# Kernel optimization log

Hardware: AMD Instinct MI355X
Metric: run time of the kernel (lower is better)

## Reference

```python
import jax, jax.numpy as jnp
from jax import lax
import numpy as np

D_MODEL = 1024
BATCH = 4
SEQ = 8192
DEPTH = 2

HEAD_DIM = 64
ROPE_THETA = 10000.0
GRID_W = 64
EPS = 1e-6
NEG_INF = -1e30

A_HEADS = 8
A_KV_HEADS = 2
A_BLOCK = 128

LRU_WIDTH = 512
LRU_BLOCKS = 8
LRU_BLOCK_W = LRU_WIDTH // LRU_BLOCKS
LRU_C = 8.0
CONV_W = 4
CONV_LEFT = 2

C_HEADS = 8
C_KV_HEADS = 2
C_HALF_WINDOW = 128
C_BLOCK = 128

D_PATTERNS = ((128, 1), (512, 4), (2048, 16))
D_GROUPS = 3
D_HEADS = 4
D_BLOCK = 64

N_BRANCH = 4
MLP_HIDDEN = 4 * D_MODEL

IN_SIZES = (
    A_HEADS * HEAD_DIM, A_KV_HEADS * HEAD_DIM, A_KV_HEADS * HEAD_DIM,
    LRU_WIDTH, LRU_WIDTH,
    C_HEADS * HEAD_DIM, C_KV_HEADS * HEAD_DIM, C_KV_HEADS * HEAD_DIM,
    D_GROUPS * D_HEADS * HEAD_DIM, D_GROUPS * D_HEADS * HEAD_DIM, D_GROUPS * D_HEADS * HEAD_DIM,
    N_BRANCH * D_MODEL,
)
N_IN = sum(IN_SIZES)


def rmsnorm(x, g):
    xf = x.astype(jnp.float32)
    y = xf * lax.rsqrt(jnp.mean(xf * xf, axis=-1, keepdims=True) + EPS) * g.astype(jnp.float32)
    return y.astype(x.dtype)


def rope_tables(pos, dim):
    inv = ROPE_THETA ** (-jnp.arange(0, dim, 2, dtype=jnp.float32) / dim)
    ang = pos.astype(jnp.float32)[:, None] * inv[None, :]
    return jnp.cos(ang), jnp.sin(ang)


def apply_rotary(x, cos, sin):
    half = x.shape[-1] // 2
    xf = x.astype(jnp.float32)
    x1, x2 = xf[..., :half], xf[..., half:]
    c, s = cos[:, None, :], sin[:, None, :]
    return jnp.concatenate([x1 * c - x2 * s, x2 * c + x1 * s], axis=-1).astype(x.dtype)


def axial_rotary(x, row_cs, col_cs):
    h = x.shape[-1] // 2
    return jnp.concatenate([apply_rotary(x[..., :h], *row_cs), apply_rotary(x[..., h:], *col_cs)], axis=-1)


def dense_block_attention(q, k, v, block):
    b, s, hk, g, hd = q.shape
    nb = s // block
    qb = jnp.moveaxis(q.reshape(b, nb, block, hk, g, hd), 1, 0)

    def one_block(qblk):
        sc = jnp.einsum('bqhgd,bkhd->bhgqk', qblk, k).astype(jnp.float32) * (hd ** -0.5)
        p = jax.nn.softmax(sc, axis=-1)
        return jnp.einsum('bhgqk,bkhd->bqhgd', p.astype(v.dtype), v)

    o = lax.map(one_block, qb)
    return jnp.moveaxis(o, 0, 1).reshape(b, s, hk * g * hd)


def banded_attention(q, k, v, half_window, block, sink=None):
    b, L, hk, g, hd = q.shape
    nb = -(-L // block)
    lp = nb * block
    nw = -(-half_window // block)
    q = jnp.pad(q, ((0, 0), (0, lp - L), (0, 0), (0, 0), (0, 0)))
    pad_k = ((0, 0), (nw * block, lp - L + nw * block), (0, 0), (0, 0))
    kb = jnp.pad(k, pad_k).reshape(b, nb + 2 * nw, block, hk, hd)
    vb = jnp.pad(v, pad_k).reshape(b, nb + 2 * nw, block, hk, hd)
    kw = jnp.concatenate([kb[:, j:j + nb] for j in range(2 * nw + 1)], axis=2)
    vw = jnp.concatenate([vb[:, j:j + nb] for j in range(2 * nw + 1)], axis=2)
    qb = q.reshape(b, nb, block, hk, g, hd)
    sc = jnp.einsum('bnqhgd,bnkhd->bnhgqk', qb, kw).astype(jnp.float32) * (hd ** -0.5)
    qpos = jnp.arange(nb)[:, None] * block + jnp.arange(block)[None, :]
    kpos = (jnp.arange(nb)[:, None] - nw) * block + jnp.arange((2 * nw + 1) * block)[None, :]
    rel = kpos[:, None, :] - qpos[:, :, None]
    valid = (jnp.abs(rel) <= half_window) & (kpos[:, None, :] >= 0) & (kpos[:, None, :] < L)
    sc = jnp.where(valid[None, :, None, None], sc, NEG_INF)
    m = jnp.max(sc, axis=-1)
    if sink is not None:
        sink_b = sink.astype(jnp.float32).reshape(hk, g)[None, None, :, :, None]
        m = jnp.maximum(m, sink_b)
    p = jnp.exp(sc - m[..., None])
    l = jnp.sum(p, axis=-1)
    if sink is not None:
        l = l + jnp.exp(sink_b - m)
    o = jnp.einsum('bnhgqk,bnkhd->bnqhgd', p.astype(v.dtype), vw).astype(jnp.float32)
    l_t = jnp.transpose(l, (0, 1, 4, 2, 3))
    lse = jnp.transpose(m, (0, 1, 4, 2, 3)) + jnp.log(l_t)
    o = (o / l_t[..., None]).reshape(b, lp, hk, g, hd)[:, :L].astype(v.dtype)
    return o, lse.reshape(b, lp, hk, g)[:, :L]


def mixer_a(q, k, v, qk_g, row_cs, col_cs):
    b, s = q.shape[:2]
    q = rmsnorm(q.reshape(b, s, A_HEADS, HEAD_DIM), qk_g[0])
    k = rmsnorm(k.reshape(b, s, A_KV_HEADS, HEAD_DIM), qk_g[1])
    v = v.reshape(b, s, A_KV_HEADS, HEAD_DIM)
    q = axial_rotary(q, row_cs, col_cs).reshape(b, s, A_KV_HEADS, A_HEADS // A_KV_HEADS, HEAD_DIM)
    k = axial_rotary(k, row_cs, col_cs)
    return dense_block_attention(q, k, v, A_BLOCK)


def rg_lru_scan(xc, gate_w, gate_b, lam, reverse):
    b, s, w = xc.shape
    xh = xc.reshape(b, s, LRU_BLOCKS, LRU_BLOCK_W)
    gl = jnp.einsum('bsnc,gncd->gbsnd', xh, gate_w.astype(jnp.float32)).reshape(2, b, s, w)
    gl = gl + gate_b.astype(jnp.float32)[:, None, None, :]
    r = jax.nn.sigmoid(gl[0])
    i = jax.nn.sigmoid(gl[1])
    log_a = -LRU_C * r * jax.nn.softplus(-lam.astype(jnp.float32))
    a = jnp.exp(log_a)
    u = jnp.sqrt(-jnp.expm1(2.0 * log_a)) * (i * xc)

    def combine(e1, e2):
        a1, b1 = e1
        a2, b2 = e2
        return a1 * a2, a2 * b1 + b2

    _, h = lax.associative_scan(combine, (a, u), axis=1, reverse=reverse)
    return h


def mixer_b(xb, yb, conv_w, conv_b, gate_w, gate_b, lam):
    s = xb.shape[1]
    xf = xb.astype(jnp.float32)
    xp = jnp.pad(xf, ((0, 0), (CONV_LEFT, CONV_W - 1 - CONV_LEFT), (0, 0)))
    xc = sum(xp[:, j:j + s] * conv_w[j].astype(jnp.float32) for j in range(CONV_W)) + conv_b.astype(jnp.float32)
    h = rg_lru_scan(xc, gate_w[0], gate_b[0], lam[0], False) + rg_lru_scan(xc, gate_w[1], gate_b[1], lam[1], True)
    return (h * jax.nn.gelu(yb.astype(jnp.float32))).astype(xb.dtype)


def mixer_c(q, k, v, sink, cs):
    b, s = q.shape[:2]
    q = apply_rotary(q.reshape(b, s, C_HEADS, HEAD_DIM), *cs).reshape(b, s, C_KV_HEADS, C_HEADS // C_KV_HEADS, HEAD_DIM)
    k = apply_rotary(k.reshape(b, s, C_KV_HEADS, HEAD_DIM), *cs)
    v = v.reshape(b, s, C_KV_HEADS, HEAD_DIM)
    o, _ = banded_attention(q, k, v, C_HALF_WINDOW, C_BLOCK, sink)
    return o.reshape(b, s, C_HEADS * HEAD_DIM)


def mixer_d(q, k, v, cs):
    b, s = q.shape[:2]
    n_h = D_GROUPS * D_HEADS
    q = apply_rotary(q.reshape(b, s, n_h, HEAD_DIM), *cs).reshape(b, s, D_GROUPS, D_HEADS, HEAD_DIM)
    k = apply_rotary(k.reshape(b, s, n_h, HEAD_DIM), *cs).reshape(b, s, D_GROUPS, D_HEADS, HEAD_DIM)
    v = v.reshape(b, s, D_GROUPS, D_HEADS, HEAD_DIM)
    outs, lses = [], []
    for gi, (window, dil) in enumerate(D_PATTERNS):
        L = s // dil

        def to_residue(t):
            t = t[:, :, gi].reshape(b, L, dil, D_HEADS, HEAD_DIM)
            return jnp.transpose(t, (0, 2, 1, 3, 4)).reshape(b * dil, L, D_HEADS, HEAD_DIM)

        o, lse = banded_attention(to_residue(q)[:, :, :, None, :], to_residue(k), to_residue(v),
                                  window // (2 * dil), D_BLOCK)
        o = jnp.transpose(o.reshape(b, dil, L, D_HEADS, HEAD_DIM), (0, 2, 1, 3, 4)).reshape(b, s, D_HEADS, HEAD_DIM)
        lse = jnp.transpose(lse.reshape(b, dil, L, D_HEADS), (0, 2, 1, 3)).reshape(b, s, D_HEADS)
        outs.append(o.astype(jnp.float32))
        lses.append(lse)
    wts = jax.nn.softmax(jnp.stack(lses, axis=0), axis=0)
    out = jnp.sum(wts[..., None] * jnp.stack(outs, axis=0), axis=0)
    return out.reshape(b, s, D_HEADS * HEAD_DIM).astype(q.dtype)


def setup_inputs(seed: int = 0) -> dict:
    key = jax.random.key(seed)
    ks = jax.random.split(key, 20)
    f32 = jnp.float32

    def nrm(k, shape, scale):
        return jax.random.normal(k, shape, f32) * scale

    a0 = jax.random.uniform(ks[9], (DEPTH, 2, LRU_WIDTH), f32, 0.9, 0.999)
    p = a0 ** (1.0 / LRU_C)
    lru_lambda = jnp.log(p) - jnp.log1p(-p)
    return {
        "x": nrm(ks[0], (BATCH, SEQ, D_MODEL), 1.0),
        "norm_mix_g": 1.0 + nrm(ks[1], (DEPTH, D_MODEL), 0.02),
        "w_in": nrm(ks[2], (DEPTH, D_MODEL, N_IN), D_MODEL ** -0.5),
        "gate_bias": nrm(ks[3], (DEPTH, N_BRANCH, D_MODEL), 0.02),
        "qk_norm_g": 1.0 + nrm(ks[4], (DEPTH, 2, HEAD_DIM), 0.02),
        "conv_w": nrm(ks[5], (DEPTH, CONV_W, LRU_WIDTH), CONV_W ** -0.5),
        "conv_b": nrm(ks[6], (DEPTH, LRU_WIDTH), 0.02),
        "lru_gate_w": nrm(ks[7], (DEPTH, 2, 2, LRU_BLOCKS, LRU_BLOCK_W, LRU_BLOCK_W), LRU_BLOCK_W ** -0.5),
        "lru_gate_b": nrm(ks[8], (DEPTH, 2, 2, LRU_WIDTH), 0.02),
        "lru_lambda": lru_lambda,
        "sink_logit": nrm(ks[10], (DEPTH, C_HEADS), 1.0),
        "w_proj_a": nrm(ks[11], (DEPTH, A_HEADS * HEAD_DIM, D_MODEL), (A_HEADS * HEAD_DIM) ** -0.5),
        "w_proj_b": nrm(ks[12], (DEPTH, LRU_WIDTH, D_MODEL), LRU_WIDTH ** -0.5),
        "w_proj_c": nrm(ks[13], (DEPTH, C_HEADS * HEAD_DIM, D_MODEL), (C_HEADS * HEAD_DIM) ** -0.5),
        "w_proj_d": nrm(ks[14], (DEPTH, D_HEADS * HEAD_DIM, D_MODEL), (D_HEADS * HEAD_DIM) ** -0.5),
        "w_out": nrm(ks[15], (DEPTH, D_MODEL, D_MODEL), D_MODEL ** -0.5),
        "norm_mlp_g": 1.0 + nrm(ks[16], (DEPTH, D_MODEL), 0.02),
        "w_mlp1": nrm(ks[17], (DEPTH, D_MODEL, MLP_HIDDEN), D_MODEL ** -0.5),
        "w_mlp2": nrm(ks[18], (DEPTH, MLP_HIDDEN, D_MODEL), MLP_HIDDEN ** -0.5),
        "norm_final_g": 1.0 + nrm(ks[19], (D_MODEL,), 0.02),
    }
# ... rest of the reference not shown
```

## Files before the change

kernel.hip:

```cpp
#include <hip/hip_runtime.h>
#include <hip/hip_cooperative_groups.h>
#include <hip/hip_bf16.h>
#include <cstdio>
#include <cstdint>
#include <cmath>
namespace cg = cooperative_groups;
namespace pg8 {
#define PG8_LAS __attribute__((address_space(3)))
typedef unsigned short bf16_t;
typedef short bf16x8 __attribute__((ext_vector_type(8)));
typedef float f32x4 __attribute__((ext_vector_type(4)));
typedef unsigned u32x4 __attribute__((ext_vector_type(4)));
constexpr int BM = 256, BK = 64, HALF = 128, HTB = HALF * BK * 2  , STAGE_BYTES = 8 * HTB, NXCD = 8, WGM = 8;

__host__ __device__ __forceinline__ int lds_byte(int r, int c) { const int st = (r >> 4) * 2 + (c >> 5), rr = r & 15, cc = c & 31, ob = rr * 64 + cc * 2; return st * 1024 + (ob ^ (((ob >> 9) & 1) << 5)); }
__host__ __device__ __forceinline__ void stage_rc(int b, int& R, int& C) { const int st = b / 1024, sb = b % 1024, swz = sb ^ (((sb >> 9) & 1) << 5); R = (st >> 1) * 16 + swz / 64; C = (st & 1) * 32 + (swz % 64) / 2; }
__host__ __device__ __forceinline__ int perm32(int rho) { const int n = rho >> 4, i = rho & 15; return 8 * (i >> 2) + 4 * n + (i & 3); }

struct Unit { int pm, pn, br; };
struct Gemm { const bf16_t* A; const bf16_t* Bt; int M, N, K, lda, ldb; };

struct StaticOrder {
    int nM, nN, nwg, G, c;
    __host__ __device__ void init(int M, int N, int G_, int c_) { nM = M / BM; nN = N / BM; nwg = nM * nN; G = G_; c = c_; }
// ... 16 lines not shown
    unsigned a0, a1, a2, a3, b1, b2, b3;
    __host__ __device__ bool next(int i, Unit& u) const { const bool ok = StaticOrder::next(i >> 2, u); u.br = i & 3; return ok; }
    __device__ __forceinline__ size_t aoff(const Unit& u) const { return u.br == 0 ? a0 : u.br == 1 ? a1 : u.br == 2 ? a2 : a3; }
    __device__ __forceinline__ size_t boff(const Unit& u) const { return u.br == 0 ? 0u : u.br == 1 ? b1 : u.br == 2 ? b2 : b3; }
    __device__ __forceinline__ int ntiles(const Unit& u, int) const { return u.br == 3 ? 4 : 8; }
};

__device__ __forceinline__ unsigned cvt_pk_bf16(float lo, float hi) { unsigned r; asm volatile("v_cvt_pk_bf16_f32 %0, %1, %2" : "=v"(r) : "v"(lo), "v"(hi)); return r; }
typedef float f32x2 __attribute__((ext_vector_type(2)));
__device__ __forceinline__ float sigm(float x) { return __builtin_amdgcn_rcpf(1.f + __builtin_amdgcn_exp2f(-1.4426950408889634f * x)); }
__device__ __forceinline__ float sg2(float z2) { return __builtin_amdgcn_rcpf(1.f + __builtin_amdgcn_exp2f(z2)); }
__device__ __forceinline__ float bflo(unsigned w) { return __uint_as_float(w << 16); }
__device__ __forceinline__ float bfhi(unsigned w) { return __uint_as_float(w & 0xffff0000u); }
typedef unsigned u32x2 __attribute__((ext_vector_type(2)));
constexpr int NPROJ = 4864, NGATE = 4096, NGT0 = NPROJ / 256;

struct EpiProj {
    static constexpr bool PERM = true, AFTER_DRAIN = false, PREFETCH = false;
    bf16_t* P;
    __device__ __forceinline__ void operator()(const f32x4 (&acc)[2][2][4][2], const Unit& u, int wr, int wc, int fr, int fq) const {
        const int row0 = u.pm * BM + wr * 64 + fr; const int col0 = u.pn * BM + wc * 32 + 8 * fq;
#pragma unroll
        for (int ai = 0; ai < 2; ++ai)
#pragma unroll
            for (int m = 0; m < 4; ++m) { bf16_t* rowp = P + (size_t)(row0 + ai * HALF + m * 16) * NPROJ + col0;
#pragma unroll
                for (int bj = 0; bj < 2; ++bj) { const f32x4 v0 = acc[ai][bj][m][0], v1 = acc[ai][bj][m][1];
                    u32x4 w; w.x = cvt_pk_bf16(v0[0], v0[1]); w.y = cvt_pk_bf16(v0[2], v0[3]); w.z = cvt_pk_bf16(v1[0], v1[1]); w.w = cvt_pk_bf16(v1[2], v1[3]);
                    *(u32x4*)(rowp + bj * HALF) = w; } }
    }
};
struct EpiGate {
    static constexpr bool PERM = true, AFTER_DRAIN = false, PREFETCH = true;
    unsigned char* Gt; const float* gbias; const float* rs; float sc;
    __device__ __forceinline__ void prefetch(const Unit& u, int wr, int fr, float (&pre)[8]) const {
#pragma unroll
        for (int i = 0; i < 8; ++i) pre[i] = rs[u.pm * BM + wr * 64 + fr + (i >> 2) * HALF + (i & 3) * 16];
    }
    __device__ __forceinline__ void operator()(const f32x4 (&acc)[2][2][4][2], const Unit& u, int wr, int wc, int fr, int fq, const float (&pre)[8]) const {
        typedef int v4i_ __attribute__((ext_vector_type(4)));
        const int row0 = u.pm * BM + wr * 64 + fr; const int g0 = u.pn * BM + wc * 32 + 8 * fq;
        f32x4 bv[2][2];
#pragma unroll
        for (int bj = 0; bj < 2; ++bj)
#pragma unroll
            for (int n = 0; n < 2; ++n) bv[bj][n] = *(const f32x4*)(gbias + g0 + bj * HALF + 4 * n) * -1.4426950408889634f;
#pragma unroll
        for (int ai = 0; ai < 2; ++ai)
#pragma unroll
            for (int m = 0; m < 4; ++m) { unsigned char* rowp = Gt + (size_t)(row0 + ai * HALF + m * 16) * NGATE + g0; const float scr_ = pre[ai * 4 + m] * sc * -1.4426950408889634f;
#pragma unroll
                for (int bj = 0; bj < 2; ++bj) { const v4i_ i0 = __builtin_bit_cast(v4i_, acc[ai][bj][m][0]), i1 = __builtin_bit_cast(v4i_, acc[ai][bj][m][1]);
                    const f32x4 v0 = (f32x4){(float)i0[0], (float)i0[1], (float)i0[2], (float)i0[3]} * scr_ + bv[bj][0], v1 = (f32x4){(float)i1[0], (float)i1[1], (float)i1[2], (float)i1[3]} * scr_ + bv[bj][1];
                    u32x2 w;
                    w.x = (unsigned)(sg2(v0[0]) * 255.f + 0.5f) | ((unsigned)(sg2(v0[1]) * 255.f + 0.5f) << 8) | ((unsigned)(sg2(v0[2]) * 255.f + 0.5f) << 16) | ((unsigned)(sg2(v0[3]) * 255.f + 0.5f) << 24);
                    w.y = (unsigned)(sg2(v1[0]) * 255.f + 0.5f) | ((unsigned)(sg2(v1[1]) * 255.f + 0.5f) << 8) | ((unsigned)(sg2(v1[2]) * 255.f + 0.5f) << 16) | ((unsigned)(sg2(v1[3]) * 255.f + 0.5f) << 24);
                    *(u32x2*)(rowp + bj * HALF) = w; } }
    }
};

struct EpiLru {
    static constexpr bool PERM = false, AFTER_DRAIN = false, PREFETCH = false;
    const bf16_t* XC; bf16_t* LA; bf16_t* U; const float* gb; const float* sp8; int TH;
    __device__ __forceinline__ void operator()(const f32x4 (&acc)[2][2][4][2], const Unit& u, int wr, int wc, int fr, int fq) const {
        const int d = u.pn >> 2, cb = u.pn & 3; const int row0 = u.pm * BM + wr * 64 + fr;
#pragma unroll
        for (int n = 0; n < 2; ++n) { const int c0 = cb * 128 + wc * 32 + n * 16 + 4 * fq;
            const f32x4 br = *(const f32x4*)(gb + (d * 2 + 0) * 512 + c0), bi = *(const f32x4*)(gb + (d * 2 + 1) * 512 + c0), sp = *(const f32x4*)(sp8 + d * 512 + c0);
            u32x2 xws[2][4];
#pragma unroll
            for (int ai = 0; ai < 2; ++ai)
#pragma unroll
                for (int m = 0; m < 4; ++m) xws[ai][m] = *(const u32x2*)(XC + (size_t)(row0 + ai * HALF + m * 16) * 512 + c0);
#pragma unroll
// ... 509 lines not shown
    float wv[32];
#pragma unroll
    for (int i = 0; i < 32; ++i) wv[i] = W[(size_t)(k0 + 2 * i + (lane >> 5)) * ldw + n0 + (lane & 31)];
#pragma unroll
    for (int i = 0; i < 32; ++i) scr[(2 * i + (lane >> 5)) * 33 + (lane & 31)] = wv[i];
    LDS_WAIT(); asm volatile("" ::: "memory");
    const int c = lane & 7;
#pragma unroll
    for (int j = 0; j < 4; ++j) { const int n = (lane >> 3) + 8 * j; const LAS float* s = scr + (8 * c) * 33 + n;
        v4u o; o.x = pk2(s[0 * 33], s[1 * 33]); o.y = pk2(s[2 * 33], s[3 * 33]); o.z = pk2(s[4 * 33], s[5 * 33]); o.w = pk2(s[6 * 33], s[7 * 33]);
        *(GAS v4u*)(WT + (size_t)(n0 + n) * ldo + k0 + 8 * c) = o; }
    LDS_WAIT(); asm volatile("" ::: "memory");
}
__device__ __forceinline__ unsigned q8(float v) { const int i = (int)rintf(v); return (unsigned)(i < -127 ? -127 : i > 127 ? 127 : i) & 255u; }
__device__ __forceinline__ unsigned pk4_fp8(float a, float b, float c_, float d) { return q8(a) | (q8(b) << 8) | (q8(c_) << 16) | (q8(d) << 24); }
__device__ __forceinline__ void transpose_item_f8(const float* W, int K, int N, int ldw, unsigned char* WT, LAS float* scr, int item, int lane, float scale, const unsigned* cm = nullptr) {
    const int nblk = N / 32, kb = item / nblk, nb = item % nblk, k0 = 64 * kb, n0 = 32 * nb;
    if (cm) scale = 127.0f / fmaxf(__uint_as_float(cm[n0 + (lane & 31)]), 1e-30f);
    float wv[32];
#pragma unroll
    for (int i = 0; i < 32; ++i) wv[i] = W[(size_t)(k0 + 2 * i + (lane >> 5)) * ldw + n0 + (lane & 31)];
#pragma unroll
    for (int i = 0; i < 32; ++i) scr[(2 * i + (lane >> 5)) * 33 + (lane & 31)] = wv[i] * scale;
    LDS_WAIT(); asm volatile("" ::: "memory");
    const int cc = lane & 7;
#pragma unroll
    for (int j = 0; j < 4; ++j) { const int n = (lane >> 3) + 8 * j; const LAS float* s = scr + (8 * cc) * 33 + n;
        v2u o; o.x = pk4_fp8(s[0 * 33], s[1 * 33], s[2 * 33], s[3 * 33]); o.y = pk4_fp8(s[4 * 33], s[5 * 33], s[6 * 33], s[7 * 33]);
        *(v2u*)(WT + (size_t)(n0 + n) * K + k0 + 8 * cc) = o; }
    LDS_WAIT(); asm volatile("" ::: "memory");
}
__device__ __forceinline__ void p0_prologue(const Ctx& c, const Args& a) {
    LAS float* scr = (LAS float*)(c.lds + c.wave * 16384);
    constexpr int I_IN = 16 * 152 + 16 * 128,     I_P = 8 * 32, I_PD = 4 * 32, I_O = 16 * 32, I_1 = 16 * 128, I_2 = 64 * 32, I_L = I_IN + 3 * I_P + I_PD + I_O + I_2;
    for (int it = c.gw; it < 2 * I_L; it += c.NGW) {
        const int l = it / I_L; int r = it % I_L; unsigned char* wl = a.ws + WS_W + (size_t)l * W_LAYER;
        if (r < 16 * 152) { transpose_item(a.in[2] + (size_t)l * 1024 * NIN, 1024, NPROJ, (bf16*)(wl + OW_IN), scr, r, c.lane, nullptr, 0, NIN); continue; } r -= 16 * 152;
        if (r < 16 * 128) { transpose_item_f8(a.in[2] + (size_t)l * 1024 * NIN + NPROJ, 1024, NGATE, NIN, wl + OW_G8, scr, r, c.lane, Q_SW); continue; } r -= 16 * 128;
        if (r < I_P) { transpose_item(a.in[11] + (size_t)l * 512 * 1024, 512, 1024, (bf16*)(wl + OW_PA), scr, r, c.lane); continue; } r -= I_P;
        if (r < I_P) { transpose_item(a.in[12] + (size_t)l * 512 * 1024, 512, 1024, (bf16*)(wl + OW_PB), scr, r, c.lane); continue; } r -= I_P;
        if (r < I_P) { transpose_item(a.in[13] + (size_t)l * 512 * 1024, 512, 1024, (bf16*)(wl + OW_PC), scr, r, c.lane); continue; } r -= I_P;
        if (r < I_PD) { transpose_item(a.in[14] + (size_t)l * 256 * 1024, 256, 1024, (bf16*)(wl + OW_PD), scr, r, c.lane, nullptr, 512); continue; } r -= I_PD;
        if (r < I_O) { transpose_item(a.in[15] + (size_t)l * 1024 * 1024, 1024, 1024, (bf16*)(wl + OW_OUT), scr, r, c.lane); continue; } r -= I_O;
        transpose_item(a.in[18] + (size_t)l * FF * 1024, FF, 1024, (bf16*)(wl + OW_2), scr, r, c.lane, nullptr, HP);
    }
    for (int idx = c.vcu * NTHREADS + c.tid; idx < 2 * 8 * FF; idx += c.G * NTHREADS) { const int l = idx / (8 * FF), seg = (idx / FF) & 7, n = idx % FF;
        const float* wp = a.in[17] + ((size_t)l * 1024 + seg * 128) * FF + n; float mx = 0.f;
#pragma unroll 16
        for (int i = 0; i < 128; ++i) mx = fmaxf(mx, fabsf(wp[(size_t)i * FF]));
        atomicMax((unsigned*)(a.ws + WS_CTL + WS_CM_OFF) + l * FF + n, __float_as_uint(mx)); }
    for (int idx = c.vcu * NTHREADS + c.tid; idx < 2048; idx += c.G * NTHREADS) ((float*)(a.ws + WS_SP))[idx] = 8.0f * log1pf(__expf(-a.in[9][idx]));
    const int gt = c.vcu * NTHREADS + c.tid, GT = c.G * NTHREADS;
    for (int idx = gt; idx < 2 * 2048 * 16; idx += GT) {
        const int l = idx / (2048 * 16), n = (idx >> 4) & 2047, k0 = (idx & 15) * 8;
        const int cl = n & 127, g = (n >> 7) & 1, cb = (n >> 8) & 3, d = n >> 10, nb = cb * 2 + (cl >> 6), dd = cl & 63;
        v4u o = (v4u){0u, 0u, 0u, 0u};
        if ((k0 >> 6) == (cl >> 6)) { const float* gw = a.in[7] + ((((size_t)(l * 2 + d) * 2 + g) * 8 + nb) * 64 + (k0 & 63)) * 64 + dd;
            o.x = pk2(gw[0], gw[64]); o.y = pk2(gw[128], gw[192]); o.z = pk2(gw[256], gw[320]); o.w = pk2(gw[384], gw[448]); }
        *(v4u*)((bf16*)(a.ws + WS_W + (size_t)l * W_LAYER + OW_G) + (size_t)n * 128 + k0) = o;
    }
}
__device__ __forceinline__ void convert_w1_i8(const Ctx& c, const Args& a) {
    LAS float* scr = (LAS float*)(c.lds + c.wave * 16384);
    for (int it = c.gw; it < 2 * 2048; it += c.NGW) { const int l = it / 2048, r = it % 2048;
        transpose_item_f8(a.in[17] + (size_t)l * 1024 * FF, 1024, FF, FF, a.ws + WS_W + (size_t)l * W_LAYER + OW_1, scr, r, c.lane, 0.f, (const unsigned*)(a.ws + WS_CTL + WS_CM_OFF) + l * FF); }
}
__device__ __forceinline__ float wave_max(float v) {
#pragma unroll
    for (int o = 1; o < 64; o <<= 1) v = fmaxf(v, __shfl_xor(v, o));
    return v;
}
// ... 213 lines not shown
    if (lse && hi == 0) lse[(long)qq * lsestride] = mhat + __builtin_amdgcn_logf(l);
}
__device__ __forceinline__ void p4_banded(const Ctx& c, bf16* PROJ, const bf16* VTC, const bf16* VTD, const bf16* KTC, const bf16* KTD, float* LSE, const float* sink, bool dummy = false) {
    constexpr int NC = 2 * 2 * 256 * 4, ND = 2 * 3 * 1024;
    for (int it = c.gw; it < NC + ND; it += c.NGW) {
        if (it < NC) { const int hq = it & 3, ti = (it >> 2) & 255, kvh = (it >> 10) & 1, b = it >> 11, h = kvh * 4 + hq;
            bf16* Q = PROJ + (size_t)b * SEQ * NPROJ + C_CQ + h * 64; const size_t to = (size_t)(b * 2 + kvh) * 256 * 2048;
            banded_item<true, 9, 3>(Q, NPROJ, KTC + to, VTC + to, dummy ? Q - C_CQ + C_BX : Q, NPROJ, nullptr, 0, SEQ, ti * 32, sink[h] * LOG2E, c.lane);
        } else { const int r = it - NC; const int b = r / 3072, g = (r / 1024) % 3, w = r & 1023, h = w >> 8, v = w & 255;
            const int sh = 2 * g, dil = 1 << sh, L = SEQ >> sh, tpr = L / 32, res = v / tpr, ti = v % tpr, gh = g * 4 + h;
            bf16* Q = PROJ + ((size_t)b * SEQ + res) * NPROJ + C_DQ + gh * 64; const size_t to = ((size_t)(b * 12 + gh) * 256 + (size_t)res * tpr) * 2048;
            banded_item<false, 5, 4>(Q, (long)dil * NPROJ, KTD + to, VTD + to, dummy ? Q - C_DQ + C_DV : Q, (long)dil * NPROJ,
                               LSE + ((size_t)b * SEQ + res) * 12 + gh, (long)dil * 12, L, ti * 32, 0.f, c.lane); }
    }
}
constexpr int SCH = 16, NCH = SEQ / SCH;
__device__ __forceinline__ void p5_scan1_combine(const Ctx& c, const bf16* LA, const bf16* U, float* AGG, const bf16* PROJ, const float* LSE, bf16* YD) {
    for (int it = c.vcu * 4 + (c.tid >> 7); it < 2 * NCH; it += c.G * 4) { const int b = it / NCH, j = it % NCH, c4 = (c.tid & 127) * 4;
#pragma unroll
        for (int dir = 0; dir < 2; ++dir) { const size_t ro = ((size_t)dir * TH + b * SEQ + j * SCH) * 512 + c4;
            v2u lw[SCH], uw[SCH];
#pragma unroll
            for (int p = 0; p < SCH; ++p) { lw[p] = *(const v2u*)(LA + ro + (size_t)p * 512); uw[p] = *(const v2u*)(U + ro + (size_t)p * 512); }
            float h[4] = {0.f, 0.f, 0.f, 0.f}, sa[4] = {0.f, 0.f, 0.f, 0.f};
#pragma unroll
            for (int i = 0; i < SCH; ++i) { const int p = dir ? SCH - 1 - i : i;
                const float l0 = bflo(lw[p].x), l1 = bfhi(lw[p].x), l2 = bflo(lw[p].y), l3 = bfhi(lw[p].y);
                h[0] = __builtin_amdgcn_exp2f(l0) * h[0] + bflo(uw[p].x); h[1] = __builtin_amdgcn_exp2f(l1) * h[1] + bfhi(uw[p].x);
                h[2] = __builtin_amdgcn_exp2f(l2) * h[2] + bflo(uw[p].y); h[3] = __builtin_amdgcn_exp2f(l3) * h[3] + bfhi(uw[p].y);
                sa[0] += l0; sa[1] += l1; sa[2] += l2; sa[3] += l3; }
            const int q = dir ? NCH - 1 - j : j;
#pragma unroll
            for (int e = 0; e < 4; ++e) { float2 v; v.x = sa[e]; v.y = h[e]; ((float2*)AGG)[((size_t)(b * 2 + dir) * 512 + c4 + e) * NCH + q] = v; } } }
    for (int t0 = c.gw; t0 < TH; t0 += 4 * c.NGW) { const int h = c.lane >> 4, d4 = (c.lane & 15) * 4;
        float ls[4][3]; v2u av[4], bv_[4], cv[4];
#pragma unroll
        for (int u = 0; u < 4; ++u) { const size_t tl = (size_t)t0 + (size_t)u * c.NGW; if (tl >= (size_t)TH) continue; ls[u][0] = LSE[tl * 12 + h]; ls[u][1] = LSE[tl * 12 + 4 + h]; ls[u][2] = LSE[tl * 12 + 8 + h];
            const bf16* pr = PROJ + tl * NPROJ + C_DQ + h * 64 + d4; av[u] = *(const v2u*)pr; bv_[u] = *(const v2u*)(pr + 256); cv[u] = *(const v2u*)(pr + 512); }
#pragma unroll
        for (int u = 0; u < 4; ++u) { const size_t tl = (size_t)t0 + (size_t)u * c.NGW; if (tl >= (size_t)TH) continue; const float l0 = ls[u][0], l1 = ls[u][1], l2 = ls[u][2];
            const float mx = fmaxf(l0, fmaxf(l1, l2)); float w0 = __builtin_amdgcn_exp2f(l0 - mx), w1 = __builtin_amdgcn_exp2f(l1 - mx), w2 = __builtin_amdgcn_exp2f(l2 - mx);
            const float inv = __builtin_amdgcn_rcpf(w0 + w1 + w2); w0 *= inv; w1 *= inv; w2 *= inv;
            const v2u a = av[u], bq = bv_[u], cq = cv[u];
            v2u o; o.x = pk2(w0 * bflo(a.x) + w1 * bflo(bq.x) + w2 * bflo(cq.x), w0 * bfhi(a.x) + w1 * bfhi(bq.x) + w2 * bfhi(cq.x));
            o.y = pk2(w0 * bflo(a.y) + w1 * bflo(bq.y) + w2 * bflo(cq.y), w0 * bfhi(a.y) + w1 * bfhi(bq.y) + w2 * bfhi(cq.y));
            *(v2u*)(YD + tl * NPROJ + C_DK + h * 64 + d4) = o; } }
}
__device__ __forceinline__ float gelu_tanh(float x) { const float z = 0.7978845608028654f * (x + 0.044715f * x * x * x); const float e = __builtin_amdgcn_exp2f(2.f * LOG2E * z); return 0.5f * x * (2.f - 2.f * __builtin_amdgcn_rcpf(1.f + e)); }
__device__ __forceinline__ void p5b_carry(const Ctx& c, const float* AGG, float* CARRY) {
    for (int w = c.gw; w < 2 * 2 * 512; w += c.NGW) { const float2* ag = (const float2*)AGG + (size_t)w * NCH + c.lane * 8;
        float2 v[8];
#pragma unroll
        for (int i = 0; i < 8; ++i) v[i] = ag[i];
        float A = 0.f, H = 0.f;
#pragma unroll
        for (int i = 0; i < 8; ++i) { H = __builtin_amdgcn_exp2f(v[i].x) * H + v[i].y; A += v[i].x; }
#pragma unroll
        for (int d = 1; d < 64; d <<= 1) { const float Ap = __shfl_up(A, d), Hp = __shfl_up(H, d); if (c.lane >= d) { H = __builtin_amdgcn_exp2f(A) * Hp + H; A += Ap; } }
        float cin = __shfl_up(H, 1); if (c.lane == 0) cin = 0.f;
        float* co = CARRY + (size_t)w * NCH + c.lane * 8; f32x4 o0, o1;
        o0.x = cin; cin = __builtin_amdgcn_exp2f(v[0].x) * cin + v[0].y; o0.y = cin; cin = __builtin_amdgcn_exp2f(v[1].x) * cin + v[1].y; o0.z = cin; cin = __builtin_amdgcn_exp2f(v[2].x) * cin + v[2].y; o0.w = cin; cin = __builtin_amdgcn_exp2f(v[3].x) * cin + v[3].y;
        o1.x = cin; cin = __builtin_amdgcn_exp2f(v[4].x) * cin + v[4].y; o1.y = cin; cin = __builtin_amdgcn_exp2f(v[5].x) * cin + v[5].y; o1.z = cin; cin = __builtin_amdgcn_exp2f(v[6].x) * cin + v[6].y; o1.w = cin;
        *(f32x4*)co = o0; *(f32x4*)(co + 4) = o1; }
}
__device__ __forceinline__ void p6_scan3(const Ctx& c, const bf16* LA, const bf16* U, const float* CARRY, const bf16* PROJ, bf16* YB) {
    for (int it = c.vcu * 4 + (c.tid >> 7); it < 2 * NCH; it += c.G * 4) { const int b = it / NCH, j = it % NCH, c4 = (c.tid & 127) * 4;
        const size_t r0 = (size_t)b * SEQ + j * SCH;
        float hf[4], hb[4];
#pragma unroll
        for (int e = 0; e < 4; ++e) { hf[e] = CARRY[((size_t)(b * 2 + 0) * 512 + c4 + e) * NCH + j]; hb[e] = CARRY[((size_t)(b * 2 + 1) * 512 + c4 + e) * NCH + (NCH - 1 - j)]; }
        v2u lw[SCH], uw[SCH]; float hs[SCH][4];
#pragma unroll
        for (int p = 0; p < SCH; ++p) { lw[p] = *(const v2u*)(LA + (r0 + p) * 512 + c4); uw[p] = *(const v2u*)(U + (r0 + p) * 512 + c4); }
#pragma unroll
        for (int p = 0; p < SCH; ++p) {
            hf[0] = __builtin_amdgcn_exp2f(bflo(lw[p].x)) * hf[0] + bflo(uw[p].x); hf[1] = __builtin_amdgcn_exp2f(bfhi(lw[p].x)) * hf[1] + bfhi(uw[p].x);
            hf[2] = __builtin_amdgcn_exp2f(bflo(lw[p].y)) * hf[2] + bflo(uw[p].y); hf[3] = __builtin_amdgcn_exp2f(bfhi(lw[p].y)) * hf[3] + bfhi(uw[p].y);
            hs[p][0] = hf[0]; hs[p][1] = hf[1]; hs[p][2] = hf[2]; hs[p][3] = hf[3]; }
#pragma unroll
// ... 112 lines not shown
#define U ((bf16*)(ws + WS_U))
#define LSE ((float*)(ws + WS_LSE))
#define AGG ((float*)(ws + WS_AGG2))
#define CARRY ((float*)(ws + WS_CARRY))
#define YD PROJ
#define KTC ((bf16*)(ws + WS_KTC))
#define KTD ((bf16*)(ws + WS_KTD))
#define HB ((bf16*)(ws + WS_H))
#define XB ((bf16*)((unsigned char*)aa.out + 64 * MiB))
#define HN8 ((unsigned char*)aa.out)
#define RS ((float*)(ws + WS_RS))
#define XF ((bf16*)(ws + WS_LA))
    int l = 0, hb = 0;
    int step = 0;
#ifndef ENMASK
#define ENMASK 0xFFFF
#endif
#define EN(k) ((ENMASK >> (k)) & 1)
#ifndef NSYNC
#define NSYNC 1
#endif
#ifndef REPMASK
#define REPMASK 0
#endif
#define REP(k) (1 + ((REPMASK >> (k)) & 1))
#define PHASE(...) do { if (step >= a.ph_lo && step < a.ph_hi) { { MKCTX(); __VA_ARGS__; } if (step + 1 < a.ph_hi) { if (step == 0) { if (a.ph_lo < 0) grid.sync();     \
            xcd_barrier(bar); \
            if (threadIdx.x == 0) { unsigned pre = 0u; const unsigned xcc = MISCW[17]; for (unsigned j = 0; j < 16; ++j) { const unsigned cj = xb_ld((unsigned*)(a.ws + WS_CTL) + 3584 + 32 * j); pre += j < xcc ? cj : 0u; } MISCW[18] = pre + MISCW[16]; } \
            __syncthreads(); } else { for (int s_ = 0; s_ < NSYNC; ++s_) xcd_barrier(bar); } } } ++step; } while (0)
#define GEMM(EPI, g, E) do { pg8::StaticOrder S_; S_.init((g).M, (g).N, c.G, c.cb); pg8::gemm_phase<EPI, pg8::StaticOrder, true, true>(c.lds, g, S_, E); } while (0)
    PHASE({ for (int rp_ = 0; rp_ < REP(0); ++rp_) p0_prologue(c, a); rms_rows_bf16(c, a.in[0], a.in[1], HN, T, HN8, RS); });
    for (l = 0; l < 2; ++l) {
        for (hb = 0; hb < 2; ++hb) {
            PHASE({ { pg8::Gemm g{HN + r0 * DMODEL, (const bf16*)(wl + OW_IN), TH, NPROJ, DMODEL, DMODEL, DMODEL}; pg8::EpiProj E{PROJ}; GEMM(pg8::EpiProj, g, E); }
                    { int k8_ = DMODEL / 2; asm volatile("" : "+s"(k8_));     pg8::Gemm g{(const bf16*)(HN8 + r0 * DMODEL), (const bf16*)(wl + OW_G8), TH, NGATE, k8_, DMODEL / 2, DMODEL / 2}; pg8::EpiGate E{GATES, a.in[3] + l * NGATE, RS + r0, 1.0f / Q_SW};
                      pg8::StaticOrder S_; S_.init(g.M, g.N, c.G, c.cb); pg8::gemm_phase<pg8::EpiGate, pg8::StaticOrder, true, true, true>(c.lds, g, S_, E); } });
            PHASE({ if (REP(12) > 1) p3_prep<true>(c, PROJ, XC, VTC, VTD, KTC, KTD, a.in[4] + l * 128, a.in[5] + l * 2048, a.in[6] + l * 512); p3_prep<false>(c, PROJ, XC, VTC, VTD, KTC, KTD, a.in[4] + l * 128, a.in[5] + l * 2048, a.in[6] + l * 512); if (l == 0 && hb == 0) { __syncthreads(); convert_w1_i8(c, a); } });
            PHASE(if (EN(4)) { int kq_ = 128; asm volatile("" : "+s"(kq_));
                    pg8::Gemm g{XC, (const bf16*)(wl + OW_G), TH, 2048, kq_, 512, 128}; pg8::EpiLru E{XC, LA, U, a.in[8] + l * 2048, (const float*)(ws + WS_SP) + l * 1024, TH}; for (int rp_ = 0; rp_ < REP(4); ++rp_) { pg8::LruOrder S_; S_.init(g.M, g.N, c.G, c.cb); pg8::gemm_phase<pg8::EpiLru, pg8::LruOrder, true, true>(c.lds, g, S_, E); }
                    if (REP(3) > 1) p4_banded(c, PROJ, VTC, VTD, KTC, KTD, LSE, a.in[10] + l * 8, true); p4_banded(c, PROJ, VTC, VTD, KTC, KTD, LSE, a.in[10] + l * 8); });
            PHASE(for (int rp_ = 0; rp_ < REP(5); ++rp_) p5_scan1_combine(c, LA, U, AGG, PROJ, LSE, YD));
            PHASE(p5b_carry(c, AGG, CARRY));
            PHASE({ for (int rp_ = 0; rp_ < REP(6); ++rp_) p6_scan3(c, LA, U, CARRY, PROJ, YB); __syncthreads(); if (REP(7) > 1) p6_attn(c, PROJ, (char*)lds, a.in[4] + l * 128, C_BX); p6_attn(c, PROJ, (char*)lds, a.in[4] + l * 128); });
            PHASE(for (int rp_ = 0; rp_ < REP(8); ++rp_) { pg8::Gemm g{PROJ, (const bf16*)(wl + OW_PA), TH, DMODEL, 512, NPROJ, 512}; pg8::EpiBranch E{GATES, MG};
                    pg8::BranchOrder S_; S_.init(g.M, g.N, c.G, c.cb); S_.a0 = C_AQ * 2; S_.a1 = C_BX * 2; S_.a2 = C_CQ * 2; S_.a3 = C_DK * 2;
                    S_.b1 = (unsigned)(OW_PB - OW_PA); S_.b2 = (unsigned)(OW_PC - OW_PA); S_.b3 = (unsigned)(OW_PD - OW_PA);
                    pg8::gemm_phase<pg8::EpiBranch, pg8::BranchOrder, true, true>(c.lds, g, S_, E); });
        }
        hb = 0;
        PHASE({ pg8::Gemm g{HN, (const bf16*)(wl + OW_OUT), T, DMODEL, DMODEL, DMODEL, DMODEL}; pg8::EpiResidB E{l == 0 ? (const void*)a.in[0] : (const void*)XB, XB, l == 0 ? 1 : 0}; GEMM(pg8::EpiResidB, g, E); });
        PHASE(rms_rows_b2b(c, XB, a.in[16] + l * DMODEL, nullptr, T, HN8, RS));
        PHASE({ int k8_ = DMODEL / 2; asm volatile("" : "+s"(k8_)); pg8::Gemm g{(const bf16*)HN8, (const bf16*)(wl + OW_1), T, FF, k8_, DMODEL / 2, DMODEL / 2}; pg8::EpiRelu2I8 E{HB, HP, RS, (const unsigned*)(ws + WS_CTL + WS_CM_OFF) + l * FF};
                pg8::StaticOrder S_; S_.init(g.M, g.N, c.G, c.cb); pg8::gemm_phase<pg8::EpiRelu2I8, pg8::StaticOrder, true, true, true>(c.lds, g, S_, E); });
        PHASE({ pg8::Gemm g{HB, (const bf16*)(wl + OW_2), T, DMODEL, FF, HP, HP}; pg8::EpiResidB E{(const void*)XB, l == 0 ? XB : XF, 0}; GEMM(pg8::EpiResidB, g, E); });
        PHASE({ if (l == 0) rms_rows_b2b(c, XB, a.in[1] + DMODEL, HN, T, HN8, RS); else rms_final_b2f(c, XF, a.in[19], a.out, T); });
    }
#undef PHASE
#undef GEMM
}

extern "C" void kernel_launch(void* const* d_in, const int* in_sizes, int n_in, void* d_out, int out_size, void* d_ws, size_t ws_size, hipStream_t stream) {
    static int grid = 0;
    if (grid == 0) {
        if (n_in != 20 || out_size != T * DMODEL || ws_size < WS_END) { fprintf(stderr, "kernel_launch: unexpected shapes (n_in %d out %d ws %zu)\n", n_in, out_size, ws_size); grid = -1; return; }
        int dev = 0, cus = 0, per_cu = 0;
        if (hipGetDevice(&dev) != hipSuccess || hipDeviceGetAttribute(&cus, hipDeviceAttributeMultiprocessorCount, dev) != hipSuccess) { grid = -1; return; }
        if (hipFuncSetAttribute((const void*)fwd, hipFuncAttributeMaxDynamicSharedMemorySize, LDS_BYTES) != hipSuccess) { fprintf(stderr, "hipFuncSetAttribute failed\n"); grid = -1; return; }
        if (hipOccupancyMaxActiveBlocksPerMultiprocessor(&per_cu, (const void*)fwd, NTHREADS, LDS_BYTES) != hipSuccess || per_cu < 1) per_cu = 1;
// ... 20 lines not shown
```

Baseline: 4.820 ms.

## Move dilated-attention V projection columns into the FP8 gate GEMM

The bf16 input-projection GEMM now stops at the C_DV column, and the last 768 columns (the dilated branch's V) are quantised to FP8 and appended to the FP8 gate GEMM. The gate epilogue gains a path for tiles past column 16*BM that rescales the accumulator and writes bf16 into PROJ. Separately, the dilated-group combine loop drops its 4-way software unroll for a simple per-token loop. This cuts bf16 matmul work, at the cost of FP8 quantisation error on the D-branch V values.

```diff
diff --git a/kernel.hip b/kernel.hip
--- a/kernel.hip
+++ b/kernel.hip
@@ -72,7 +72,7 @@
 };
 struct EpiGate {
     static constexpr bool PERM = true, AFTER_DRAIN = false, PREFETCH = true;
-    unsigned char* Gt; const float* gbias; const float* rs; float sc;
+    unsigned char* Gt; const float* gbias; const float* rs; float sc; bf16_t* P;
     __device__ __forceinline__ void prefetch(const Unit& u, int wr, int fr, float (&pre)[8]) const {
 #pragma unroll
         for (int i = 0; i < 8; ++i) pre[i] = rs[u.pm * BM + wr * 64 + fr + (i >> 2) * HALF + (i & 3) * 16];
@@ -80,6 +80,16 @@
     __device__ __forceinline__ void operator()(const f32x4 (&acc)[2][2][4][2], const Unit& u, int wr, int wc, int fr, int fq, const float (&pre)[8]) const {
         typedef int v4i_ __attribute__((ext_vector_type(4)));
         const int row0 = u.pm * BM + wr * 64 + fr; const int g0 = u.pn * BM + wc * 32 + 8 * fq;
+        if (u.pn >= 16) {
+#pragma unroll
+            for (int ai = 0; ai < 2; ++ai)
+#pragma unroll
+                for (int m = 0; m < 4; ++m) { bf16_t* rowp = P + (size_t)(row0 + ai * HALF + m * 16) * NPROJ + g0; const float f = pre[ai * 4 + m] * sc;
+#pragma unroll
+                    for (int bj = 0; bj < 2; ++bj) { const v4i_ i0 = __builtin_bit_cast(v4i_, acc[ai][bj][m][0]), i1 = __builtin_bit_cast(v4i_, acc[ai][bj][m][1]);
+                        u32x4 w; w.x = cvt_pk_bf16((float)i0[0] * f, (float)i0[1] * f); w.y = cvt_pk_bf16((float)i0[2] * f, (float)i0[3] * f); w.z = cvt_pk_bf16((float)i1[0] * f, (float)i1[1] * f); w.w = cvt_pk_bf16((float)i1[2] * f, (float)i1[3] * f);
+                        *(u32x4*)(rowp + bj * HALF) = w; } }
+            return; }
         f32x4 bv[2][2];
 #pragma unroll
         for (int bj = 0; bj < 2; ++bj)
@@ -655,11 +665,12 @@
 }
 __device__ __forceinline__ void p0_prologue(const Ctx& c, const Args& a) {
     LAS float* scr = (LAS float*)(c.lds + c.wave * 16384);
-    constexpr int I_IN = 16 * 152 + 16 * 128,     I_P = 8 * 32, I_PD = 4 * 32, I_O = 16 * 32, I_1 = 16 * 128, I_2 = 64 * 32, I_L = I_IN + 3 * I_P + I_PD + I_O + I_2;
+    constexpr int I_IN = 16 * 128 + 16 * 128 + 16 * 24,     I_P = 8 * 32, I_PD = 4 * 32, I_O = 16 * 32, I_1 = 16 * 128, I_2 = 64 * 32, I_L = I_IN + 3 * I_P + I_PD + I_O + I_2;
     for (int it = c.gw; it < 2 * I_L; it += c.NGW) {
         const int l = it / I_L; int r = it % I_L; unsigned char* wl = a.ws + WS_W + (size_t)l * W_LAYER;
-        if (r < 16 * 152) { transpose_item(a.in[2] + (size_t)l * 1024 * NIN, 1024, NPROJ, (bf16*)(wl + OW_IN), scr, r, c.lane, nullptr, 0, NIN); continue; } r -= 16 * 152;
+        if (r < 16 * 128) { transpose_item(a.in[2] + (size_t)l * 1024 * NIN, 1024, C_DV, (bf16*)(wl + OW_IN), scr, r, c.lane, nullptr, 0, NIN); continue; } r -= 16 * 128;
         if (r < 16 * 128) { transpose_item_f8(a.in[2] + (size_t)l * 1024 * NIN + NPROJ, 1024, NGATE, NIN, wl + OW_G8, scr, r, c.lane, Q_SW); continue; } r -= 16 * 128;
+        if (r < 16 * 24) { transpose_item_f8(a.in[2] + (size_t)l * 1024 * NIN + C_DV, 1024, 768, NIN, wl + OW_G8 + (size_t)NGATE * 1024, scr, r, c.lane, Q_SW); continue; } r -= 16 * 24;
         if (r < I_P) { transpose_item(a.in[11] + (size_t)l * 512 * 1024, 512, 1024, (bf16*)(wl + OW_PA), scr, r, c.lane); continue; } r -= I_P;
         if (r < I_P) { transpose_item(a.in[12] + (size_t)l * 512 * 1024, 512, 1024, (bf16*)(wl + OW_PB), scr, r, c.lane); continue; } r -= I_P;
         if (r < I_P) { transpose_item(a.in[13] + (size_t)l * 512 * 1024, 512, 1024, (bf16*)(wl + OW_PC), scr, r, c.lane); continue; } r -= I_P;
@@ -939,19 +950,15 @@
             const int q = dir ? NCH - 1 - j : j;
 #pragma unroll
             for (int e = 0; e < 4; ++e) { float2 v; v.x = sa[e]; v.y = h[e]; ((float2*)AGG)[((size_t)(b * 2 + dir) * 512 + c4 + e) * NCH + q] = v; } } }
-    for (int t0 = c.gw; t0 < TH; t0 += 4 * c.NGW) { const int h = c.lane >> 4, d4 = (c.lane & 15) * 4;
-        float ls[4][3]; v2u av[4], bv_[4], cv[4];
-#pragma unroll
-        for (int u = 0; u < 4; ++u) { const size_t tl = (size_t)t0 + (size_t)u * c.NGW; if (tl >= (size_t)TH) continue; ls[u][0] = LSE[tl * 12 + h]; ls[u][1] = LSE[tl * 12 + 4 + h]; ls[u][2] = LSE[tl * 12 + 8 + h];
-            const bf16* pr = PROJ + tl * NPROJ + C_DQ + h * 64 + d4; av[u] = *(const v2u*)pr; bv_[u] = *(const v2u*)(pr + 256); cv[u] = *(const v2u*)(pr + 512); }
-#pragma unroll
-        for (int u = 0; u < 4; ++u) { const size_t tl = (size_t)t0 + (size_t)u * c.NGW; if (tl >= (size_t)TH) continue; const float l0 = ls[u][0], l1 = ls[u][1], l2 = ls[u][2];
-            const float mx = fmaxf(l0, fmaxf(l1, l2)); float w0 = __builtin_amdgcn_exp2f(l0 - mx), w1 = __builtin_amdgcn_exp2f(l1 - mx), w2 = __builtin_amdgcn_exp2f(l2 - mx);
-            const float inv = __builtin_amdgcn_rcpf(w0 + w1 + w2); w0 *= inv; w1 *= inv; w2 *= inv;
-            const v2u a = av[u], bq = bv_[u], cq = cv[u];
-            v2u o; o.x = pk2(w0 * bflo(a.x) + w1 * bflo(bq.x) + w2 * bflo(cq.x), w0 * bfhi(a.x) + w1 * bfhi(bq.x) + w2 * bfhi(cq.x));
-            o.y = pk2(w0 * bflo(a.y) + w1 * bflo(bq.y) + w2 * bflo(cq.y), w0 * bfhi(a.y) + w1 * bfhi(bq.y) + w2 * bfhi(cq.y));
-            *(v2u*)(YD + tl * NPROJ + C_DK + h * 64 + d4) = o; } }
+    for (int tl = c.gw; tl < TH; tl += c.NGW) { const int h = c.lane >> 4, d4 = (c.lane & 15) * 4;
+        const float l0 = LSE[(size_t)tl * 12 + h], l1 = LSE[(size_t)tl * 12 + 4 + h], l2 = LSE[(size_t)tl * 12 + 8 + h];
+        const float mx = fmaxf(l0, fmaxf(l1, l2)); float w0 = __builtin_amdgcn_exp2f(l0 - mx), w1 = __builtin_amdgcn_exp2f(l1 - mx), w2 = __builtin_amdgcn_exp2f(l2 - mx);
+        const float inv = __builtin_amdgcn_rcpf(w0 + w1 + w2); w0 *= inv; w1 *= inv; w2 *= inv;
+        const bf16* pr = PROJ + (size_t)tl * NPROJ + C_DQ + h * 64 + d4;
+        const v2u a = *(const v2u*)pr, bq = *(const v2u*)(pr + 256), cq = *(const v2u*)(pr + 512);
+        v2u o; o.x = pk2(w0 * bflo(a.x) + w1 * bflo(bq.x) + w2 * bflo(cq.x), w0 * bfhi(a.x) + w1 * bfhi(bq.x) + w2 * bfhi(cq.x));
+        o.y = pk2(w0 * bflo(a.y) + w1 * bflo(bq.y) + w2 * bflo(cq.y), w0 * bfhi(a.y) + w1 * bfhi(bq.y) + w2 * bfhi(cq.y));
+        *(v2u*)(YD + (size_t)tl * NPROJ + C_DK + h * 64 + d4) = o; }
 }
 __device__ __forceinline__ float gelu_tanh(float x) { const float z = 0.7978845608028654f * (x + 0.044715f * x * x * x); const float e = __builtin_amdgcn_exp2f(2.f * LOG2E * z); return 0.5f * x * (2.f - 2.f * __builtin_amdgcn_rcpf(1.f + e)); }
 __device__ __forceinline__ void p5b_carry(const Ctx& c, const float* AGG, float* CARRY) {
@@ -1130,8 +1137,8 @@
     PHASE({ for (int rp_ = 0; rp_ < REP(0); ++rp_) p0_prologue(c, a); rms_rows_bf16(c, a.in[0], a.in[1], HN, T, HN8, RS); });
     for (l = 0; l < 2; ++l) {
         for (hb = 0; hb < 2; ++hb) {
-            PHASE({ { pg8::Gemm g{HN + r0 * DMODEL, (const bf16*)(wl + OW_IN), TH, NPROJ, DMODEL, DMODEL, DMODEL}; pg8::EpiProj E{PROJ}; GEMM(pg8::EpiProj, g, E); }
-                    { int k8_ = DMODEL / 2; asm volatile("" : "+s"(k8_));     pg8::Gemm g{(const bf16*)(HN8 + r0 * DMODEL), (const bf16*)(wl + OW_G8), TH, NGATE, k8_, DMODEL / 2, DMODEL / 2}; pg8::EpiGate E{GATES, a.in[3] + l * NGATE, RS + r0, 1.0f / Q_SW};
+            PHASE({ { pg8::Gemm g{HN + r0 * DMODEL, (const bf16*)(wl + OW_IN), TH, C_DV, DMODEL, DMODEL, DMODEL}; pg8::EpiProj E{PROJ}; GEMM(pg8::EpiProj, g, E); }
+                    { int k8_ = DMODEL / 2; asm volatile("" : "+s"(k8_));     pg8::Gemm g{(const bf16*)(HN8 + r0 * DMODEL), (const bf16*)(wl + OW_G8), TH, NGATE + 768, k8_, DMODEL / 2, DMODEL / 2}; pg8::EpiGate E{GATES, a.in[3] + l * NGATE, RS + r0, 1.0f / Q_SW, PROJ};
                       pg8::StaticOrder S_; S_.init(g.M, g.N, c.G, c.cb); pg8::gemm_phase<pg8::EpiGate, pg8::StaticOrder, true, true, true>(c.lds, g, S_, E); } });
             PHASE({ if (REP(12) > 1) p3_prep<true>(c, PROJ, XC, VTC, VTD, KTC, KTD, a.in[4] + l * 128, a.in[5] + l * 2048, a.in[6] + l * 512); p3_prep<false>(c, PROJ, XC, VTC, VTD, KTC, KTD, a.in[4] + l * 128, a.in[5] + l * 2048, a.in[6] + l * 512); if (l == 0 && hb == 0) { __syncthreads(); convert_w1_i8(c, a); } });
             PHASE(if (EN(4)) { int kq_ = 128; asm volatile("" : "+s"(kq_));
```

New measurement: 4.755 ms. About the same (-1.4%).
